# Optimization experiments

Hardware: AMD Instinct MI355X
Metric: run time of the kernel (lower is better)

Reference implementation:

```python
import math
import jax, jax.numpy as jnp
from jax import lax

D_MODEL = 1024
BATCH = 2
SEQ = 16384
DEPTH = 4

GRID_W = 64
CTX_LEN = 256
N_BRANCH = 4
MIX_W = D_MODEL // 2
HEAD_DIM = 64
S5_GROUP_CH = 16
S5_GROUPS = MIX_W // S5_GROUP_CH
S5_STATE = 64
S5_DT_MIN = 1e-3
S5_DT_MAX = 1e-1
CONV_W = 3
NA_HEADS = MIX_W // HEAD_DIM
NA_ROWS = 8
NA_COLS = 16
GQA_Q_HEADS = MIX_W // HEAD_DIM
GQA_KV_HEADS = 2
GQA_KV_W = GQA_KV_HEADS * HEAD_DIM
ATTN_BLOCK = 128
WINDOW = 128
ROPE_BASE = 10000.0
ROPE_PAIRS = HEAD_DIM // 4
EPS = 1e-6
NEG_INF = -1e30
BRANCH_NAMES = ("s5", "conv", "na", "gqa")
PROJ_LAYOUT = (
    ("s5_u", MIX_W), ("s5_gate", MIX_W),
    ("conv_v", MIX_W), ("conv_b", MIX_W), ("conv_c", MIX_W), ("conv_gate", MIX_W),
    ("na_q", MIX_W), ("na_k", MIX_W), ("na_v", MIX_W), ("na_gate", MIX_W),
    ("gqa_q", MIX_W), ("gqa_k", GQA_KV_W), ("gqa_v", GQA_KV_W), ("gqa_gate", MIX_W),
    ("merge_s5", D_MODEL), ("merge_conv", D_MODEL), ("merge_na", D_MODEL), ("merge_gqa", D_MODEL),
)
N_IN = sum(size for _, size in PROJ_LAYOUT)
ALL_NAMES = tuple(name for name, _ in PROJ_LAYOUT)
CTX_KV_NAMES = ("s5_u", "na_k", "na_v", "gqa_k", "gqa_v")


def _rmsnorm(x, g):
    xf = x.astype(jnp.float32)
    y = xf * lax.rsqrt(jnp.mean(xf * xf, axis=-1, keepdims=True) + EPS)
    return (y * g.astype(jnp.float32)).astype(x.dtype)


def _adaln(cvec, w_ada, b_ada):
    mod = jax.nn.silu(cvec) @ w_ada + b_ada
    shift, scale, gate = jnp.split(mod[:, None, :], 3, axis=-1)
    return shift, scale, gate


def _project(h, w_in, names):
    out = {}
    start = 0
    for name, size in PROJ_LAYOUT:
        if name in names:
            out[name] = h @ w_in[:, start:start + size]
        start += size
    return out


def _heads(z, n_heads):
    b, n, _ = z.shape
    return z.reshape(b, n, n_heads, HEAD_DIM)


def _rope_2d(x):
    n = x.shape[1]
    t = jnp.arange(n, dtype=jnp.int32)
    row = (t // GRID_W).astype(jnp.float32)
    col = (t % GRID_W).astype(jnp.float32)
    inv = ROPE_BASE ** (-jnp.arange(ROPE_PAIRS, dtype=jnp.float32) / ROPE_PAIRS)
    ang = jnp.concatenate([row[:, None] * inv, col[:, None] * inv], axis=-1)[None, :, None, :]
    cos = jnp.cos(ang).astype(x.dtype)
    sin = jnp.sin(ang).astype(x.dtype)
    half = x.shape[-1] // 2
    x1, x2 = x[..., :half], x[..., half:]
    return jnp.concatenate([x1 * cos - x2 * sin, x2 * cos + x1 * sin], axis=-1)


def _cplx_combine(e1, e2):
    a1r, a1i, b1r, b1i = e1
    a2r, a2i, b2r, b2i = e2
    ar = a1r * a2r - a1i * a2i
    ai = a1r * a2i + a1i * a2r
    br = a2r * b1r - a2i * b1i + b2r
    bi = a2r * b1i + a2i * b1r + b2i
    return ar, ai, br, bi


def _s5_discretise(a_re, a_im, log_dt, b_re, b_im):
    f32 = jnp.float32
    a_re = a_re.astype(f32)
    a_im = a_im.astype(f32)
    dt = jnp.exp(log_dt.astype(f32))[:, None]
    mag = jnp.exp(dt * a_re)
    abr = mag * jnp.cos(dt * a_im)
    abi = mag * jnp.sin(dt * a_im)
    den = a_re * a_re + a_im * a_im
    fr = ((abr - 1.0) * a_re + abi * a_im) / den
    fi = (abi * a_re - (abr - 1.0) * a_im) / den
    b_re = b_re.astype(f32)
    b_im = b_im.astype(f32)
    bbr = fr[..., None] * b_re - fi[..., None] * b_im
    bbi = fr[..., None] * b_im + fi[..., None] * b_re
    return abr, abi, bbr, bbi


def _s5_states(ug, p, d, h0, reverse):
    abr, abi, bbr, bbi = _s5_discretise(p["s5_a_re"][d], p["s5_a_im"][d], p["s5_log_dt"][d],
                                        p["s5_b_re"][d], p["s5_b_im"][d])
    abr, abi, bbr, bbi = (t.astype(ug.dtype) for t in (abr, abi, bbr, bbi))
    xr = jnp.einsum("blgh,gph->blgp", ug, bbr)
    xi = jnp.einsum("blgh,gph->blgp", ug, bbi)
    if h0 is not None:
        h0r, h0i = h0
        first = -1 if reverse else 0
        xr = xr.at[:, first].add(abr * h0r - abi * h0i)
        xi = xi.at[:, first].add(abr * h0i + abi * h0r)
    shape = (1, ug.shape[1]) + abr.shape
    _, _, hr, hi = lax.associative_scan(
        _cplx_combine,
        (jnp.broadcast_to(abr, shape), jnp.broadcast_to(abi, shape), xr, xi),
        reverse=reverse, axis=1)
    return hr, hi


def _s5_readout(states, c_re, c_im):
    hr, hi = states
    return jnp.einsum("blgp,ghp->blgh", hr, c_re) - jnp.einsum("blgp,ghp->blgh", hi, c_im)


def _s5_output(ug, st_f, st_b, p):
    y = (_s5_readout(st_f, p["s5_c_re"][0], p["s5_c_im"][0])
         + _s5_readout(st_b, p["s5_c_re"][1], p["s5_c_im"][1])
         + p["s5_d"] * ug)
    y = jax.nn.gelu(y.reshape(ug.shape[0], ug.shape[1], MIX_W))
    return y * jax.nn.sigmoid(y @ p["s5_w_glu"])


def _groups(u):
    b, n, _ = u.shape
    return u.reshape(b, n, S5_GROUPS, S5_GROUP_CH)


def _short_conv(z, p):
    n = z["conv_v"].shape[1]
    zz = z["conv_c"] * z["conv_v"]
    pad = CONV_W // 2
    zp = jnp.pad(zz, ((0, 0), (pad, pad), (0, 0)))
    y = p["conv_b"]
    for tap in range(CONV_W):
        y = y + zp[:, tap:tap + n] * p["conv_w"][tap]
    return z["conv_b"] * y


def _ctx_attention(q, k, v, sink):
    b, n, hq, dh = q.shape
    hkv = k.shape[2]
    g = hq // hkv
    qg = q.reshape(b, n, hkv, g, dh)
    s = jnp.einsum("bqkgd,bskd->bkgqs", qg, k).astype(jnp.float32) * dh ** -0.5
    if sink is not None:
        s_sink = jnp.broadcast_to(sink.astype(jnp.float32).reshape(1, hkv, g, 1, 1), (b, hkv, g, n, 1))
        s = jnp.concatenate([s, s_sink], axis=-1)
    pr = jax.nn.softmax(s, axis=-1)[..., :k.shape[1]].astype(v.dtype)
    return jnp.einsum("bkgqs,bskd->bqkgd", pr, v).reshape(b, n, hq * dh)


def _na_latent(q, k, v, k_ctx, v_ctx, rel_bias):
    b, n, h, dh = q.shape
    rows = n // GRID_W
    kh = min(NA_ROWS, rows)
    nk = kh * GRID_W
    qg = q.reshape(b, rows, GRID_W, h, dh)
    kg = k.reshape(b, rows, GRID_W, h, dh)
    vg = v.reshape(b, rows, GRID_W, h, dh)
    qcol = jnp.arange(GRID_W, dtype=jnp.int32)
    kcol = jnp.tile(qcol, kh)
    krow = jnp.repeat(jnp.arange(kh, dtype=jnp.int32), GRID_W)
    cs = jnp.clip(qcol - NA_COLS // 2, 0, GRID_W - NA_COLS)
    col_ok = (kcol[None, :] >= cs[:, None]) & (kcol[None, :] < cs[:, None] + NA_COLS)
    dj_idx = jnp.clip(kcol[None, :] - qcol[:, None] + NA_COLS - 1, 0, 2 * NA_COLS - 2)
    scale = dh ** -0.5

    def row_block(r):
        rs = jnp.clip(r - kh // 2, 0, rows - kh)
        q_r = lax.dynamic_index_in_dim(qg, r, axis=1, keepdims=False)
        k_r = lax.dynamic_slice_in_dim(kg, rs, kh, axis=1).reshape(b, nk, h, dh)
        v_r = lax.dynamic_slice_in_dim(vg, rs, kh, axis=1).reshape(b, nk, h, dh)
        di_idx = rs + krow - r + NA_ROWS - 1
        bias = rel_bias[:, di_idx[None, :], dj_idx].astype(jnp.float32)
        s_lat = jnp.einsum("bqhd,bkhd->bhqk", q_r, k_r).astype(jnp.float32) * scale + bias
        s_lat = jnp.where(col_ok, s_lat, NEG_INF)
        s_ctx = jnp.einsum("bqhd,bkhd->bhqk", q_r, k_ctx).astype(jnp.float32) * scale
        pr = jax.nn.softmax(jnp.concatenate([s_lat, s_ctx], axis=-1), axis=-1).astype(v.dtype)
        return (jnp.einsum("bhqk,bkhd->bqhd", pr[..., :nk], v_r)
                + jnp.einsum("bhqk,bkhd->bqhd", pr[..., nk:], v_ctx))

    out = lax.map(row_block, jnp.arange(rows, dtype=jnp.int32))
    return out.transpose(1, 0, 2, 3, 4).reshape(b, n, h * dh)


def _gqa_latent(q, k, v, k_ctx, v_ctx, sink):
    b, n, hq, dh = q.shape
    hkv = k.shape[2]
    g = hq // hkv
    nb = n // ATTN_BLOCK
    span = ATTN_BLOCK + 2 * WINDOW
    pad = ((0, 0), (WINDOW, WINDOW), (0, 0), (0, 0))
    kp = jnp.pad(k, pad)
    vp = jnp.pad(v, pad)
    qi = jnp.arange(ATTN_BLOCK, dtype=jnp.int32)
    si = jnp.arange(span, dtype=jnp.int32)
    band = jnp.abs(si[None, :] - WINDOW - qi[:, None]) <= WINDOW
    sink_l = jnp.broadcast_to(sink.astype(jnp.float32).reshape(1, hkv, g, 1, 1), (b, hkv, g, ATTN_BLOCK, 1))
    n_ctx = k_ctx.shape[1]
    scale = dh ** -0.5

    def block(i):
        start = i * ATTN_BLOCK
        q_i = lax.dynamic_slice_in_dim(q, start, ATTN_BLOCK, axis=1).reshape(b, ATTN_BLOCK, hkv, g, dh)
        k_i = lax.dynamic_slice_in_dim(kp, start, span, axis=1)
        v_i = lax.dynamic_slice_in_dim(vp, start, span, axis=1)
        kpos = start - WINDOW + si
        ok = band & ((kpos >= 0) & (kpos < n))[None, :]
        s_lat = jnp.where(ok, jnp.einsum("bqkgd,bskd->bkgqs", q_i, k_i).astype(jnp.float32) * scale, NEG_INF)
        s_ctx = jnp.einsum("bqkgd,bckd->bkgqc", q_i, k_ctx).astype(jnp.float32) * scale
        pr = jax.nn.softmax(jnp.concatenate([s_lat, s_ctx, sink_l], axis=-1), axis=-1).astype(v.dtype)
        o = (jnp.einsum("bkgqs,bskd->bqkgd", pr[..., :span], v_i)
             + jnp.einsum("bkgqc,bckd->bqkgd", pr[..., span:span + n_ctx], v_ctx))
        return o.reshape(b, ATTN_BLOCK, hq * dh)

    out = lax.map(block, jnp.arange(nb, dtype=jnp.int32))
    return out.transpose(1, 0, 2, 3).reshape(b, n, hq * dh)


def _merge(z, ys, p):
    out = None
    for k, (name, y) in enumerate(zip(BRANCH_NAMES, ys)):
        gated = y * jax.nn.silu(z[name + "_gate"])
        contrib = jax.nn.sigmoid(z["merge_" + name]) * (gated @ p["w_br"][k])
        out = contrib if out is None else out + contrib
    return out @ p["w_out"]


def _layer(x, ctx, c, c_ctx, p, update_ctx):
# ... rest of the reference not shown
```

## Files before the change

kernel.hip:

```cpp
#include <hip/hip_runtime.h>
#include <hip/hip_cooperative_groups.h>
#include <cstdio>
namespace cg = cooperative_groups;

#ifdef ONLY
#define ONLYP(i) (ONLY == (i))
#else
#define ONLYP(i) 1
#endif
#ifndef MULTI_LAUNCH
#define MULTI_LAUNCH 0
#endif

#define DI __device__ __forceinline__
typedef unsigned short bf16_t;
typedef __attribute__((ext_vector_type(8))) short bf16x8;
typedef __attribute__((ext_vector_type(16))) float f32x16;
typedef __attribute__((ext_vector_type(2))) float f32x2;
typedef __attribute__((ext_vector_type(2))) __bf16 bfx2;
#define MFMA32(a, b, c) __builtin_amdgcn_mfma_f32_32x32x16_bf16((a), (b), (c), 0, 0, 0)

constexpr int R = 16640;
constexpr int NLAT = 16384;
constexpr int LDZ = 6400;
constexpr int LDT = 16640;
constexpr int NCH = 1040;
constexpr float LOG2E = 1.4426950408889634f;
constexpr int C_S5U = 0, C_S5G = 512, C_CV = 1024, C_CB = 1536, C_CC = 2048, C_CG = 2560, C_NQ = 3072, C_NK = 3584,
              C_NV = 4096, C_NG = 4608, C_GQ = 5120, C_GK = 5632, C_GV = 5760, C_GG = 5888;
constexpr int NPHASE = 1 + 2 * 4 * 8;

constexpr size_t al256(size_t x) { return (x + 255) & ~(size_t)255; }
constexpr size_t OFF_H = 0;
constexpr size_t OFF_Z = OFF_H + al256((size_t)R * 1024 * 2);
constexpr size_t OFF_VTN = OFF_Z + al256((size_t)R * LDZ * 2);
constexpr size_t OFF_VTG = OFF_VTN + al256((size_t)512 * LDT * 2);
constexpr size_t OFF_Y = OFF_VTG + al256((size_t)128 * LDT * 2);
constexpr size_t OFF_MIX = OFF_Y + al256((size_t)R * 512 * 2);
constexpr size_t OFF_HIN = OFF_MIX + al256((size_t)R * 1024 * 2);
constexpr size_t OFF_E = OFF_HIN + al256((size_t)NCH * 8192 * 2);
constexpr size_t OFF_CTXS = OFF_E + al256((size_t)NCH * 8192 * 4);
constexpr size_t OFF_WINT = OFF_CTXS + al256((size_t)512 * 1024 * 4);
constexpr size_t OFF_WMT = OFF_WINT + al256((size_t)4 * 6400 * 1024 * 2);
constexpr size_t OFF_WBRT = OFF_WMT + al256((size_t)4 * 4096 * 1024 * 2);
constexpr size_t OFF_WOUTT = OFF_WBRT + al256((size_t)16 * 1024 * 512 * 2);
constexpr size_t OFF_WGLUT = OFF_WOUTT + al256((size_t)4 * 1024 * 1024 * 2);
constexpr size_t OFF_S5M = OFF_WGLUT + al256((size_t)4 * 512 * 512 * 2);
constexpr size_t OFF_S5WE = OFF_S5M + al256((size_t)128 * 65536 * 2);
constexpr size_t OFF_S5R = OFF_S5WE + al256((size_t)128 * 65536 * 2);
constexpr size_t OFF_A16 = OFF_S5R + al256((size_t)128 * 65536 * 2);
constexpr size_t OFF_MOD = OFF_A16 + al256((size_t)4 * 2 * 32 * 64 * 2 * 4);
constexpr size_t OFF_ROPE = OFF_MOD + al256((size_t)4 * 3 * 3072 * 4);
constexpr size_t WS_TOTAL = OFF_ROPE + al256((size_t)256 * 16 * 2 * 4);

struct Params {
  const float *x, *c, *ctx, *c_ctx, *norm_g, *w_ada, *b_ada, *w_in, *s5_a_re, *s5_a_im, *s5_log_dt, *s5_b_re, *s5_b_im,
      *s5_c_re, *s5_c_im, *s5_d, *s5_w_glu, *conv_w, *conv_b, *na_q_g, *na_k_g, *na_rel_bias, *gqa_q_g, *gqa_k_g, *gqa_sink,
      *w_br, *w_out;
  float* out;
  char* ws;
  DI bf16_t* H() const { return (bf16_t*)(ws + OFF_H); }
  DI bf16_t* Z() const { return (bf16_t*)(ws + OFF_Z); }
  DI bf16_t* VtN() const { return (bf16_t*)(ws + OFF_VTN); }
  DI bf16_t* VtG() const { return (bf16_t*)(ws + OFF_VTG); }
  DI bf16_t* Y() const { return (bf16_t*)(ws + OFF_Y); }
  DI bf16_t* MIX() const { return (bf16_t*)(ws + OFF_MIX); }
  DI bf16_t* HIN() const { return (bf16_t*)(ws + OFF_HIN); }
  DI float* E() const { return (float*)(ws + OFF_E); }
  DI float* CTXS() const { return (float*)(ws + OFF_CTXS); }
  DI bf16_t* WinT() const { return (bf16_t*)(ws + OFF_WINT); }
  DI bf16_t* WmT() const { return (bf16_t*)(ws + OFF_WMT); }
  DI bf16_t* WbrT() const { return (bf16_t*)(ws + OFF_WBRT); }
  DI bf16_t* WoutT() const { return (bf16_t*)(ws + OFF_WOUTT); }
  DI bf16_t* WgluT() const { return (bf16_t*)(ws + OFF_WGLUT); }
  DI bf16_t* S5M() const { return (bf16_t*)(ws + OFF_S5M); }
  DI bf16_t* S5We() const { return (bf16_t*)(ws + OFF_S5WE); }
  DI bf16_t* S5R() const { return (bf16_t*)(ws + OFF_S5R); }
  DI float* A16() const { return (float*)(ws + OFF_A16); }
  DI float* MOD() const { return (float*)(ws + OFF_MOD); }
  DI float* ROPE() const { return (float*)(ws + OFF_ROPE); }
};

DI float bf2f(bf16_t v) { return __uint_as_float(((unsigned)v) << 16); }
DI unsigned pk2(float a, float b) {
  f32x2 v = {a, b};
  bfx2 r = __builtin_convertvector(v, bfx2);
  return __builtin_bit_cast(unsigned, r);
}
DI bf16_t f2bf(float a) { return (bf16_t)(pk2(a, 0.f) & 0xffffu); }
DI float lo_bf(unsigned u) { return __uint_as_float(u << 16); }
DI float hi_bf(unsigned u) { return __uint_as_float(u & 0xffff0000u); }
DI float sigmoidf_(float x) { return 1.f / (1.f + __expf(-x)); }
DI float siluf_(float x) { return x / (1.f + __expf(-x)); }
DI int crow(int i, int h) { return (i & 3) + 8 * (i >> 2) + 4 * h; }
DI bf16x8 ld16(const bf16_t* p) { return *reinterpret_cast<const bf16x8*>(p); }

template <int NI>
DI void gemm_main(f32x16 (&acc)[2][NI], const bf16_t* Abase, int lda, int akoff, int astep, const bf16_t* Bt, int ldb, int K,
                  bf16_t* sm, int tid) {
  const int lane = tid & 63, wid = tid >> 6, wm = wid >> 1, wn = wid & 1, r = lane & 31, h = lane >> 5;
  const int lrow = tid >> 3, lkc = tid & 7;
  const int aoff0 = lrow * lda + akoff, a32 = 32 * lda;
  const int boff0 = lrow * ldb + lkc * 8, b32 = 32 * ldb;
  const int soff0 = lrow * 64 + ((lkc ^ ((lrow >> 1) & 7)) * 8);
  bf16_t* As = sm;
  bf16_t* Bs = sm + 2 * 8192;
  bf16x8 ra[4], rb[2 * NI];
  const int nk = K >> 6;
#pragma unroll
  for (int i = 0; i < 4; ++i) ra[i] = ld16(Abase + aoff0 + i * a32);
#pragma unroll
  for (int i = 0; i < 2 * NI; ++i) rb[i] = ld16(Bt + boff0 + i * b32);
#pragma unroll
  for (int i = 0; i < 4; ++i) *reinterpret_cast<bf16x8*>(As + soff0 + i * 2048) = ra[i];
#pragma unroll
  for (int i = 0; i < 2 * NI; ++i) *reinterpret_cast<bf16x8*>(Bs + soff0 + i * 2048) = rb[i];
  __syncthreads();
  const int ar0 = wm * 64 + r, br0 = wn * 32 * NI + r;
  const int asw = (ar0 >> 1) & 7, bsw = (br0 >> 1) & 7;
  for (int kt = 0; kt < nk; ++kt) {
    const int cur = kt & 1;
    const bool more = (kt + 1 < nk);
    if (more) {
      const bf16_t* An_ = Abase + (size_t)(kt + 1) * astep;
      const bf16_t* Bn_ = Bt + (kt + 1) * 64;
#pragma unroll
      for (int i = 0; i < 4; ++i) ra[i] = ld16(An_ + aoff0 + i * a32);
#pragma unroll
      for (int i = 0; i < 2 * NI; ++i) rb[i] = ld16(Bn_ + boff0 + i * b32);
    }
    const bf16_t* Ac = As + cur * 8192 + ar0 * 64;
    const bf16_t* Bc = Bs + cur * 8192 + br0 * 64;
#pragma unroll
    for (int ks = 0; ks < 4; ++ks) {
      bf16x8 a[2], b[NI];
#pragma unroll
      for (int i = 0; i < 2; ++i) a[i] = *reinterpret_cast<const bf16x8*>(Ac + i * 2048 + (((ks * 2 + h) ^ asw) * 8));
#pragma unroll
      for (int i = 0; i < NI; ++i) b[i] = *reinterpret_cast<const bf16x8*>(Bc + i * 2048 + (((ks * 2 + h) ^ bsw) * 8));
#pragma unroll
      for (int mi = 0; mi < 2; ++mi)
#pragma unroll
        for (int ni = 0; ni < NI; ++ni) acc[mi][ni] = MFMA32(a[mi], b[ni], acc[mi][ni]);
    }
    if (more) {
      bf16_t* An = As + (cur ^ 1) * 8192 + soff0;
      bf16_t* Bn = Bs + (cur ^ 1) * 8192 + soff0;
#pragma unroll
      for (int i = 0; i < 4; ++i) *reinterpret_cast<bf16x8*>(An + i * 2048) = ra[i];
#pragma unroll
      for (int i = 0; i < 2 * NI; ++i) *reinterpret_cast<bf16x8*>(Bn + i * 2048) = rb[i];
    }
    __syncthreads();
  }
}

template <int NI>
DI void zero_acc(f32x16 (&acc)[2][NI]) {
#pragma unroll
  for (int a = 0; a < 2; ++a)
#pragma unroll
    for (int b = 0; b < NI; ++b)
#pragma unroll
      for (int i = 0; i < 16; ++i) acc[a][b][i] = 0.f;
}

DI void sincos_(float x, float* sn, float* cs) {
  float n = rintf(x * 0.63661977236758134f);
  float rr = fmaf(-n, 1.57079625129699707031f, x);
  rr = fmaf(-n, 7.54978941586159635335e-08f, rr);
  float r2 = rr * rr;
  float sp = rr + rr * r2 * (-1.6666654611e-1f + r2 * (8.3321608736e-3f + r2 * (-1.9515295891e-4f)));
  float cp = 1.f + r2 * (-0.5f + r2 * (4.166664568298827e-2f + r2 * (-1.388731625493765e-3f + r2 * 2.443315711809948e-5f)));
  int q = ((int)n) & 3;
  float s_ = (q & 1) ? cp : sp;
  float c_ = (q & 1) ? sp : cp;
  if (q == 1 || q == 2) c_ = -c_;
  if (q >= 2) s_ = -s_;
  *sn = s_;
  *cs = c_;
}

DI void prep_transpose(const float* src, int ld, bf16_t* dst, int K, int k0, int n0, float* tile, int tid) {
  const int nn = tid & 63, kq = tid >> 6;
#pragma unroll 4
  for (int i = 0; i < 16; ++i) {
    int kk = kq + 4 * i;
    tile[kk * 65 + nn] = src[(size_t)(k0 + kk) * ld + n0 + nn];
  }
  __syncthreads();
#pragma unroll
  for (int i = 0; i < 2; ++i) {
    int c = tid + 256 * i;
    int n2 = c >> 3, kc = c & 7;
    uint4 w;
    w.x = pk2(tile[(kc * 8 + 0) * 65 + n2], tile[(kc * 8 + 1) * 65 + n2]);
    w.y = pk2(tile[(kc * 8 + 2) * 65 + n2], tile[(kc * 8 + 3) * 65 + n2]);
    w.z = pk2(tile[(kc * 8 + 4) * 65 + n2], tile[(kc * 8 + 5) * 65 + n2]);
    w.w = pk2(tile[(kc * 8 + 6) * 65 + n2], tile[(kc * 8 + 7) * 65 + n2]);
    *reinterpret_cast<uint4*>(dst + (size_t)(n0 + n2) * K + k0 + kc * 8) = w;
  }
  __syncthreads();
}

DI void prep_s5(const Params& p, int L, int g, float* sm, int tid) {
  float* apow = sm;
  float* fco = sm + 2176;
  float* bbar = sm + 2304;
  float* Kt = sm + 4352;
  const size_t gm = (size_t)(L * 32 + g) * 65536;
  for (int d = 0; d < 2; ++d) {
    const int dg = (L * 2 + d) * 32 + g;
    if (tid < 64) {
      const int pp = tid;
      float dt = expf(p.s5_log_dt[dg]);
      float are = p.s5_a_re[dg * 64 + pp], aim = p.s5_a_im[dg * 64 + pp];
      float mag = expf(dt * are);
      float sn, cs;
      sincos_(dt * aim, &sn, &cs);
      float abr = mag * cs, abi = mag * sn;
      float den = are * are + aim * aim;
      float fr = ((abr - 1.f) * are + abi * aim) / den;
      float fi = (abi * are - (abr - 1.f) * aim) / den;
      fco[pp * 2] = fr;
      fco[pp * 2 + 1] = fi;
      float pr = 1.f, pi = 0.f;
      apow[pp * 2] = 1.f;
      apow[pp * 2 + 1] = 0.f;
      for (int t = 1; t <= 16; ++t) {
        float nr = pr * abr - pi * abi, ni = pr * abi + pi * abr;
        pr = nr; pi = ni;
        apow[(t * 64 + pp) * 2] = pr;
        apow[(t * 64 + pp) * 2 + 1] = pi;
      }
      p.A16()[(dg * 64 + pp) * 2] = pr;
      p.A16()[(dg * 64 + pp) * 2 + 1] = pi;
    }
    __syncthreads();
    for (int i = 0; i < 4; ++i) {
      int idx = tid + 256 * i;
      int pp = idx >> 4;
      float br = p.s5_b_re[(size_t)dg * 1024 + idx], bi = p.s5_b_im[(size_t)dg * 1024 + idx];
      float fr = fco[pp * 2], fi = fco[pp * 2 + 1];
      bbar[idx * 2] = fr * br - fi * bi;
      bbar[idx * 2 + 1] = fr * bi + fi * br;
    }
    __syncthreads();
    {
      const int hp = tid >> 4, hh = tid & 15;
      float kacc[16];
#pragma unroll
      for (int t = 0; t < 16; ++t) kacc[t] = 0.f;
      for (int pp = 0; pp < 64; ++pp) {
        float cr = p.s5_c_re[((size_t)dg * 16 + hp) * 64 + pp], ci = p.s5_c_im[((size_t)dg * 16 + hp) * 64 + pp];
        float br = bbar[(pp * 16 + hh) * 2], bi = bbar[(pp * 16 + hh) * 2 + 1];
        float xr = cr * br - ci * bi, xi = cr * bi + ci * br;
#pragma unroll
        for (int t = 0; t < 16; ++t) kacc[t] += xr * apow[(t * 64 + pp) * 2] - xi * apow[(t * 64 + pp) * 2 + 1];
      }
#pragma unroll
      for (int t = 0; t < 16; ++t) Kt[(d * 16 + t) * 256 + tid] = kacc[t];
    }
    for (int i = 0; i < 128; ++i) {
      int idx = tid + 256 * i;
      int k = idx & 255, nn = idx >> 8;
      int pp = nn >> 1, ri = nn & 1, j = k >> 4, hh = k & 15;
      int e = (d == 0) ? (15 - j) : j;
      float ar = apow[(e * 64 + pp) * 2], ai = apow[(e * 64 + pp) * 2 + 1];
      float br = bbar[(pp * 16 + hh) * 2], bi = bbar[(pp * 16 + hh) * 2 + 1];
      float v = ri ? (ar * bi + ai * br) : (ar * br - ai * bi);
      p.S5We()[gm + (size_t)(d * 128 + nn) * 256 + k] = f2bf(v);
    }
    for (int i = 0; i < 128; ++i) {
      int idx = tid + 256 * i;
      int kk = idx & 127, n = idx >> 7;
      int pp = kk >> 1, ri = kk & 1, t16 = n >> 4, hp = n & 15;
      int pw = (d == 0) ? (t16 + 1) : (16 - t16);
      float cr = p.s5_c_re[((size_t)dg * 16 + hp) * 64 + pp], ci = p.s5_c_im[((size_t)dg * 16 + hp) * 64 + pp];
      float ar = apow[(pw * 64 + pp) * 2], ai = apow[(pw * 64 + pp) * 2 + 1];
      float v = ri ? -(cr * ai + ci * ar) : (cr * ar - ci * ai);
      p.S5R()[gm + (size_t)n * 256 + d * 128 + kk] = f2bf(v);
    }
    __syncthreads();
  }
  for (int i = 0; i < 256; ++i) {
    int idx = tid + 256 * i;
    int k = idx & 255, n = idx >> 8;
    int t16 = n >> 4, hp = n & 15, j = k >> 4, hh = k & 15;
    float v = 0.f;
    if (j <= t16) v += Kt[(0 * 16 + (t16 - j)) * 256 + hp * 16 + hh];
    if (j >= t16) v += Kt[(1 * 16 + (j - t16)) * 256 + hp * 16 + hh];
    if (j == t16 && hp == hh) v += p.s5_d[(L * 32 + g) * 16 + hh];
    p.S5M()[gm + (size_t)n * 256 + k] = f2bf(v);
  }
  __syncthreads();
}

DI void prep_adaln(const Params& p, int L, int cb, float* sm, int tid) {
  float* sv = sm;
  float* red = sm + 3072;
  for (int idx = tid; idx < 3072; idx += 256) {
    int v = idx >> 10, k = idx & 1023;
    float cv = (v < 2) ? p.c[v * 1024 + k] : p.c_ctx[k];
    sv[idx] = siluf_(cv);
  }
  __syncthreads();
  const int cl = tid & 63, kq = tid >> 6, col = cb * 64 + cl;
  float a0 = 0.f, a1 = 0.f, a2 = 0.f;
  const float* w = p.w_ada + (size_t)L * 1024 * 3072 + col;
#pragma unroll 8
  for (int k = kq * 256; k < kq * 256 + 256; ++k) {
    float wv = w[(size_t)k * 3072];
    a0 += sv[k] * wv;
    a1 += sv[1024 + k] * wv;
    a2 += sv[2048 + k] * wv;
  }
  red[(kq * 3 + 0) * 64 + cl] = a0;
  red[(kq * 3 + 1) * 64 + cl] = a1;
  red[(kq * 3 + 2) * 64 + cl] = a2;
  __syncthreads();
  if (kq == 0) {
    float bb = p.b_ada[L * 3072 + col];
    for (int v = 0; v < 3; ++v) {
      float s = red[(0 * 3 + v) * 64 + cl] + red[(1 * 3 + v) * 64 + cl] + red[(2 * 3 + v) * 64 + cl] + red[(3 * 3 + v) * 64 + cl];
      p.MOD()[(L * 3 + v) * 3072 + col] = s + bb;
    }
  }
  __syncthreads();
}

DI void phase_prep(const Params& p, float* sm, int tid) {
  constexpr int N_S5 = 128, N_ADA = 192, N_TR_L = 3456, N_TR = 4 * N_TR_L;
  constexpr int TOTAL = N_S5 + N_ADA + 1 + N_TR;
  for (int item = blockIdx.x; item < TOTAL; item += gridDim.x) {
    if (item < N_S5) {
      prep_s5(p, item >> 5, item & 31, sm, tid);
    } else if (item < N_S5 + N_ADA) {
      int it = item - N_S5;
      prep_adaln(p, it / 48, it % 48, sm, tid);
    } else if (item == N_S5 + N_ADA) {
      for (int idx = tid; idx < 256 * 16; idx += 256) {
        int pos = idx >> 4, i = idx & 15;
        float inv = exp2f(-(float)i * (13.287712379549449f / 16.f));
        float sn, cs;
        sincos_((float)pos * inv, &sn, &cs);
        p.ROPE()[idx * 2] = cs;
        p.ROPE()[idx * 2 + 1] = sn;
      }
    } else {
      int it = item - (N_S5 + N_ADA + 1);
      int L = it / N_TR_L, tt = it % N_TR_L;
      const float* src; bf16_t* dst; int ld, K, kt, nt;
      if (tt < 1600) {
        kt = tt / 100; nt = tt % 100; src = p.w_in + (size_t)L * 1024 * 10496; ld = 10496; K = 1024;
        dst = p.WinT() + (size_t)L * 6400 * 1024;
      } else if (tt < 2624) {
        int t2 = tt - 1600; kt = t2 / 64; nt = t2 % 64; src = p.w_in + (size_t)L * 1024 * 10496 + 6400; ld = 10496; K = 1024;
        dst = p.WmT() + (size_t)L * 4096 * 1024;
      } else if (tt < 3136) {
        int t2 = tt - 2624; int kb = t2 / 128; int t3 = t2 % 128; kt = t3 / 16; nt = t3 % 16;
        src = p.w_br + (size_t)(L * 4 + kb) * 512 * 1024; ld = 1024; K = 512;
        dst = p.WbrT() + (size_t)(L * 4 + kb) * 1024 * 512;
      } else if (tt < 3392) {
        int t2 = tt - 3136; kt = t2 / 16; nt = t2 % 16; src = p.w_out + (size_t)L * 1024 * 1024; ld = 1024; K = 1024;
        dst = p.WoutT() + (size_t)L * 1024 * 1024;
      } else {
        int t2 = tt - 3392; kt = t2 / 8; nt = t2 % 8; src = p.s5_w_glu + (size_t)L * 512 * 512; ld = 512; K = 512;
        dst = p.WgluT() + (size_t)L * 512 * 512;
      }
      prep_transpose(src, ld, dst, K, kt * 64, nt * 64, sm, tid);
    }
  }
}

DI void phase_norm(const Params& p, int b, int L, int tid) {
  const int wid = tid >> 6, lane = tid & 63;
  const float* g = p.norm_g + L * 1024;
  for (int item = blockIdx.x; item < R / 4; item += gridDim.x) {
    const int row = item * 4 + wid;
    const float* src;
    const float* mod;
    if (row < NLAT) {
      src = (L == 0 ? p.x : (const float*)p.out) + ((size_t)b * NLAT + row) * 1024;
      mod = p.MOD() + (L * 3 + b) * 3072;
    } else {
      src = (L == 0 ? p.ctx : (const float*)p.CTXS()) + ((size_t)b * 256 + (row - NLAT)) * 1024;
      mod = p.MOD() + (L * 3 + 2) * 3072;
    }
    float4 v[4];
    float ss = 0.f;
#pragma unroll
    for (int j = 0; j < 4; ++j) {
      v[j] = *reinterpret_cast<const float4*>(src + j * 256 + lane * 4);
      ss += v[j].x * v[j].x + v[j].y * v[j].y + v[j].z * v[j].z + v[j].w * v[j].w;
    }
#pragma unroll
    for (int o = 32; o >= 1; o >>= 1) ss += __shfl_xor(ss, o);
    const float rs = rsqrtf(ss * (1.f / 1024.f) + 1e-6f);
#pragma unroll
    for (int j = 0; j < 4; ++j) {
      const int col = j * 256 + lane * 4;
      float4 g4 = *reinterpret_cast<const float4*>(g + col);
      float4 sh = *reinterpret_cast<const float4*>(mod + col);
      float4 sc = *reinterpret_cast<const float4*>(mod + 1024 + col);
      float y0 = v[j].x * rs * g4.x * (1.f + sc.x) + sh.x;
      float y1 = v[j].y * rs * g4.y * (1.f + sc.y) + sh.y;
      float y2 = v[j].z * rs * g4.z * (1.f + sc.z) + sh.z;
      float y3 = v[j].w * rs * g4.w * (1.f + sc.w) + sh.w;
      uint2 w;
      w.x = pk2(y0, y1);
      w.y = pk2(y2, y3);
      *reinterpret_cast<uint2*>(p.H() + (size_t)row * 1024 + col) = w;
    }
  }
}

DI void phase_p1(const Params& p, int b, int L, bf16_t* sm, int tid) {
  const int lane = tid & 63, wid = tid >> 6, wm = wid >> 1, wn = wid & 1, r = lane & 31, h = lane >> 5;
  for (int tile = blockIdx.x; tile < 130 * 50; tile += gridDim.x) {
    const int mt = tile / 50, nt = tile % 50;
    const int m0 = mt * 128, n0 = nt * 128;
    f32x16 acc[2][2];
    zero_acc<2>(acc);
    const bf16_t* Abase = p.H() + (size_t)m0 * 1024;
    gemm_main<2>(acc, Abase, 1024, (tid & 7) * 8, 64,
              p.WinT() + (size_t)L * 6400 * 1024 + (size_t)n0 * 1024, 1024, 1024, sm, tid);
    const int nw = n0 + wn * 64;
    const int mw = m0 + wm * 64;
    int kind = 0;
    const float* gvec = nullptr;
    float mult = 1.f;
    bool rope = false;
    bf16_t* vt = nullptr;
    if (nw >= C_NQ && nw < C_NK) { kind = 1; gvec = p.na_q_g + L * 64; mult = 0.125f * LOG2E; }
    else if (nw >= C_NK && nw < C_NV) { kind = 1; gvec = p.na_k_g + L * 64; }
    else if (nw >= C_NV && nw < C_NG) { kind = 2; vt = p.VtN() + (size_t)(nw - C_NV) * LDT; }
    else if (nw >= C_GQ && nw < C_GK) { kind = 1; gvec = p.gqa_q_g + L * 64; mult = 0.125f * LOG2E; rope = (m0 < NLAT); }
    else if (nw >= C_GK && nw < C_GV) { kind = 1; gvec = p.gqa_k_g + L * 64; rope = (m0 < NLAT); }
    else if (nw >= C_GV && nw < C_GG) { kind = 2; vt = p.VtG() + (size_t)(nw - C_GV) * LDT; }
    if (kind == 0) {
#pragma unroll
      for (int mi = 0; mi < 2; ++mi)
#pragma unroll
        for (int ni = 0; ni < 2; ++ni)
#pragma unroll
          for (int i = 0; i < 16; ++i) {
            int row = mw + mi * 32 + crow(i, h);
            p.Z()[(size_t)row * LDZ + nw + ni * 32 + r] = f2bf(acc[mi][ni][i]);
          }
    } else if (kind == 1) {
      const float g0 = gvec[r], g1 = gvec[32 + r];
#pragma unroll
      for (int mi = 0; mi < 2; ++mi)
#pragma unroll
        for (int i = 0; i < 16; ++i) {
          float a = acc[mi][0][i], c2 = acc[mi][1][i];
          float ss = a * a + c2 * c2;
#pragma unroll
          for (int o = 16; o >= 1; o >>= 1) ss += __shfl_xor(ss, o);
          float rs = rsqrtf(ss * (1.f / 64.f) + 1e-6f);
          a = a * rs * g0;
          c2 = c2 * rs * g1;
          int row = mw + mi * 32 + crow(i, h);
          if (rope) {
            int pos = (r < 16) ? (row >> 6) : (row & 63);
            float cs = p.ROPE()[(pos * 16 + (r & 15)) * 2], sn = p.ROPE()[(pos * 16 + (r & 15)) * 2 + 1];
            float a2 = a * cs - c2 * sn;
            float c3 = c2 * cs + a * sn;
            a = a2; c2 = c3;
          }
          p.Z()[(size_t)row * LDZ + nw + r] = f2bf(a * mult);
          p.Z()[(size_t)row * LDZ + nw + 32 + r] = f2bf(c2 * mult);
        }
    } else {
#pragma unroll
      for (int mi = 0; mi < 2; ++mi)
#pragma unroll
        for (int ni = 0; ni < 2; ++ni)
#pragma unroll
          for (int i4 = 0; i4 < 4; ++i4) {
            int row0 = mw + mi * 32 + i4 * 8 + 4 * h;
            uint2 w;
            w.x = pk2(acc[mi][ni][i4 * 4 + 0], acc[mi][ni][i4 * 4 + 1]);
            w.y = pk2(acc[mi][ni][i4 * 4 + 2], acc[mi][ni][i4 * 4 + 3]);
            *reinterpret_cast<uint2*>(vt + (size_t)(ni * 32 + r) * LDT + row0) = w;
          }
    }
  }
}

DI void phase_s5e_conv(const Params& p, int b, int L, bf16_t* sm, int tid) {
  const int lane = tid & 63, wid = tid >> 6, wm = wid >> 1, wn = wid & 1, r = lane & 31, h = lane >> 5;
  constexpr int NT_E = 32 * 9 * 2;
  constexpr int NT_C = R * 64 / 256;
  for (int item = blockIdx.x; item < NT_E + NT_C; item += gridDim.x) {
    if (item < NT_E) {
      const int g = item / 18, rem = item % 18, mt = rem >> 1, nt = rem & 1;
      const int m0 = mt * 128, n0 = nt * 128;
      f32x16 acc[2][2];
      zero_acc<2>(acc);
      const bf16_t* Ub = p.Z() + C_S5U + g * 16;
      gemm_main<2>(acc, Ub + (size_t)m0 * 16 * LDZ, 16 * LDZ, ((tid & 7) >> 1) * LDZ + (tid & 1) * 8, 4 * LDZ, p.S5We() + (size_t)(L * 32 + g) * 65536 + (size_t)n0 * 256, 256, 256, sm, tid);
#pragma unroll
      for (int mi = 0; mi < 2; ++mi)
#pragma unroll
        for (int ni = 0; ni < 2; ++ni)
#pragma unroll
          for (int i = 0; i < 16; ++i) {
            int m = m0 + wm * 64 + mi * 32 + crow(i, h);
            int n = n0 + wn * 64 + ni * 32 + r;
            if (m < NCH) p.E()[((size_t)m * 32 + g) * 256 + n] = acc[mi][ni][i];
          }
    } else {
      const int idx = (item - NT_E) * 256 + tid;
      const int row = idx >> 6, ch = (idx & 63) * 8;
      const int lo = (row < NLAT) ? 0 : NLAT, hi = (row < NLAT) ? (NLAT - 1) : (R - 1);
      const bf16_t* zr = p.Z() + (size_t)row * LDZ;
      float zz[3][8];
#pragma unroll
      for (int t = 0; t < 3; ++t) {
        int rr = row + t - 1;
        if (rr >= lo && rr <= hi) {
          uint4 cv = *reinterpret_cast<const uint4*>(p.Z() + (size_t)rr * LDZ + C_CV + ch);
          uint4 cc = *reinterpret_cast<const uint4*>(p.Z() + (size_t)rr * LDZ + C_CC + ch);
          zz[t][0] = lo_bf(cv.x) * lo_bf(cc.x); zz[t][1] = hi_bf(cv.x) * hi_bf(cc.x);
          zz[t][2] = lo_bf(cv.y) * lo_bf(cc.y); zz[t][3] = hi_bf(cv.y) * hi_bf(cc.y);
          zz[t][4] = lo_bf(cv.z) * lo_bf(cc.z); zz[t][5] = hi_bf(cv.z) * hi_bf(cc.z);
          zz[t][6] = lo_bf(cv.w) * lo_bf(cc.w); zz[t][7] = hi_bf(cv.w) * hi_bf(cc.w);
        } else {
#pragma unroll
          for (int j = 0; j < 8; ++j) zz[t][j] = 0.f;
        }
      }
      uint4 cb = *reinterpret_cast<const uint4*>(zr + C_CB + ch);
      uint4 cg_ = *reinterpret_cast<const uint4*>(zr + C_CG + ch);
      float bv[8] = {lo_bf(cb.x), hi_bf(cb.x), lo_bf(cb.y), hi_bf(cb.y), lo_bf(cb.z), hi_bf(cb.z), lo_bf(cb.w), hi_bf(cb.w)};
      float gv[8] = {lo_bf(cg_.x), hi_bf(cg_.x), lo_bf(cg_.y), hi_bf(cg_.y), lo_bf(cg_.z), hi_bf(cg_.z), lo_bf(cg_.w), hi_bf(cg_.w)};
      float o[8];
#pragma unroll
      for (int j = 0; j < 8; ++j) {
        float y = p.conv_b[L * 512 + ch + j] + zz[0][j] * p.conv_w[(L * 3 + 0) * 512 + ch + j] +
                  zz[1][j] * p.conv_w[(L * 3 + 1) * 512 + ch + j] + zz[2][j] * p.conv_w[(L * 3 + 2) * 512 + ch + j];
        o[j] = bv[j] * y * siluf_(gv[j]);
      }
      uint4 w;
      w.x = pk2(o[0], o[1]); w.y = pk2(o[2], o[3]); w.z = pk2(o[4], o[5]); w.w = pk2(o[6], o[7]);
      *reinterpret_cast<uint4*>(p.Z() + (size_t)row * LDZ + C_CG + ch) = w;
    }
  }
}

DI void phase_s5y(const Params& p, int b, int L, bf16_t* sm, int tid) {
  const int lane = tid & 63, wid = tid >> 6, wm = wid >> 1, wn = wid & 1, r = lane & 31, h = lane >> 5;
  for (int item = blockIdx.x; item < 32 * 18; item += gridDim.x) {
    const int g = item / 18, rem = item % 18, mt = rem >> 1, nt = rem & 1;
    const int m0 = mt * 128, n0 = nt * 128;
    f32x16 acc[2][2];
    zero_acc<2>(acc);
    const bf16_t* Ub = p.Z() + C_S5U + g * 16;
    gemm_main<2>(acc, Ub + (size_t)m0 * 16 * LDZ, 16 * LDZ, ((tid & 7) >> 1) * LDZ + (tid & 1) * 8, 4 * LDZ, p.S5M() + (size_t)(L * 32 + g) * 65536 + (size_t)n0 * 256, 256, 256, sm, tid);
    const bf16_t* Hb = p.HIN() + g * 256;
    gemm_main<2>(acc, Hb + (size_t)m0 * 8192, 8192, (tid & 7) * 8, 64, p.S5R() + (size_t)(L * 32 + g) * 65536 + (size_t)n0 * 256, 256, 256, sm, tid);
#pragma unroll
    for (int mi = 0; mi < 2; ++mi)
#pragma unroll
      for (int ni = 0; ni < 2; ++ni)
#pragma unroll
        for (int i = 0; i < 16; ++i) {
          int m = m0 + wm * 64 + mi * 32 + crow(i, h);
          int n = n0 + wn * 64 + ni * 32 + r;
          if (m < NCH) {
            float y = acc[mi][ni][i];
            float z = 1.5957691216057308f * (y + 0.044715f * y * y * y);
            y = y * sigmoidf_(z);
            p.Y()[(size_t)(m * 16 + (n >> 4)) * 512 + g * 16 + (n & 15)] = f2bf(y);
          }
        }
  }
}

DI void phase_glu(const Params& p, int b, int L, bf16_t* sm, int tid) {
  const int lane = tid & 63, wid = tid >> 6, wm = wid >> 1, wn = wid & 1, r = lane & 31, h = lane >> 5;
  for (int tile = blockIdx.x; tile < 130 * 4; tile += gridDim.x) {
    const int mt = tile >> 2, nt = tile & 3;
    const int m0 = mt * 128, n0 = nt * 128;
    f32x16 acc[2][2];
    zero_acc<2>(acc);
    const bf16_t* Ab = p.Y() + (size_t)m0 * 512;
    gemm_main<2>(acc, Ab, 512, (tid & 7) * 8, 64,
              p.WgluT() + (size_t)L * 512 * 512 + (size_t)n0 * 512, 512, 512, sm, tid);
#pragma unroll
    for (int mi = 0; mi < 2; ++mi)
#pragma unroll
      for (int ni = 0; ni < 2; ++ni)
#pragma unroll
        for (int i = 0; i < 16; ++i) {
          int row = m0 + wm * 64 + mi * 32 + crow(i, h);
          int col = n0 + wn * 64 + ni * 32 + r;
          float yv = bf2f(p.Y()[(size_t)row * 512 + col]);
          bf16_t* gp = p.Z() + (size_t)row * LDZ + C_S5G + col;
          float gt = bf2f(*gp);
          *gp = f2bf(yv * sigmoidf_(acc[mi][ni][i]) * siluf_(gt));
        }
  }
}

DI void attn_item(const Params& p, int L, int mode, int head, int q_row0, int na_r, const float* bias_s, int lane) {
  const int r = lane & 31, h = lane >> 5;
  int qcol, kcol, gcol;
  const bf16_t* vt;
  if (mode == 0 || mode == 2) {
    qcol = C_NQ + head * 64; kcol = C_NK + head * 64; gcol = C_NG + head * 64;
    vt = p.VtN() + (size_t)(head * 64) * LDT;
  } else {
    qcol = C_GQ + head * 64; kcol = C_GK + (head >> 2) * 64; gcol = C_GG + head * 64;
    vt = p.VtG() + (size_t)((head >> 2) * 64) * LDT;
  }
  bf16x8 qf[4];
  {
    const bf16_t* qp = p.Z() + (size_t)(q_row0 + r) * LDZ + qcol + h * 8;
#pragma unroll
    for (int ks = 0; ks < 4; ++ks) qf[ks] = ld16(qp + ks * 16);
  }
  float m_run = -1e30f, l_run = 0.f;
  f32x16 O0, O1;
#pragma unroll
  for (int i = 0; i < 16; ++i) { O0[i] = 0.f; O1[i] = 0.f; }
  const int ntiles = (mode == 0) ? 24 : (mode == 1 ? 17 : 8);
  const int rs = min(max(na_r - 4, 0), 256 - 8);
  const int qc = (q_row0 & 63) + r;
  const int cs0 = min(max(qc - 8, 0), 48);
  for (int it = 0; it < ntiles; ++it) {
    int krow0, mtype = 0;
    if (it < 8) {
      krow0 = NLAT + it * 32;
    } else if (mode == 0) {
      int kt = it - 8;
      krow0 = (rs + (kt >> 1)) * 64 + (kt & 1) * 32;
      mtype = 1;
    } else {
      krow0 = q_row0 - 128 + (it - 8) * 32;
      if (krow0 < 0 || krow0 >= NLAT) continue;
      mtype = 2;
    }
    f32x16 S;
#pragma unroll
    for (int i = 0; i < 16; ++i) S[i] = 0.f;
    {
      const bf16_t* kp = p.Z() + (size_t)(krow0 + r) * LDZ + kcol + h * 8;
#pragma unroll
      for (int ks = 0; ks < 4; ++ks) {
        bf16x8 kf = ld16(kp + ks * 16);
        S = MFMA32(kf, qf[ks], S);
      }
    }
    if (mtype == 1) {
      const int kt = it - 8;
      const int kcb = (kt & 1) * 32;
      const int di = rs + (kt >> 1) - na_r + 7;
      const float* brow = bias_s + head * 465 + di * 31;
#pragma unroll
      for (int i = 0; i < 16; ++i) {
        int kc = kcb + crow(i, h);
        bool ok = (unsigned)(kc - cs0) < 16u;
        int dj = min(max(kc - qc + 15, 0), 30);
        float bv = brow[dj];
        S[i] = ok ? (S[i] + bv) : -INFINITY;
      }
    } else if (mtype == 2) {
      const int tq = q_row0 + r;
#pragma unroll
      for (int i = 0; i < 16; ++i) {
        int tk = krow0 + crow(i, h);
        int df = tk - tq;
        bool ok = (df <= 128) && (df >= -128);
        S[i] = ok ? S[i] : -INFINITY;
      }
    }
    float mx = S[0];
#pragma unroll
    for (int i = 1; i < 16; ++i) mx = fmaxf(mx, S[i]);
    mx = fmaxf(mx, __shfl_xor(mx, 32));
    const float mn = fmaxf(m_run, mx);
    const float alpha = __builtin_amdgcn_exp2f(m_run - mn);
    m_run = mn;
    float rsum = 0.f;
#pragma unroll
    for (int i = 0; i < 16; ++i) {
      float pv = __builtin_amdgcn_exp2f(S[i] - mn);
      S[i] = pv;
      rsum += pv;
    }
    l_run = l_run * alpha + rsum;
#pragma unroll
    for (int i = 0; i < 16; ++i) { O0[i] *= alpha; O1[i] *= alpha; }
    union { bf16x8 v; unsigned u[4]; } pb0, pb1;
#pragma unroll
    for (int j = 0; j < 4; ++j) {
      pb0.u[j] = pk2(S[2 * j], S[2 * j + 1]);
      pb1.u[j] = pk2(S[8 + 2 * j], S[8 + 2 * j + 1]);
    }
    {
      const bf16_t* vp0 = vt + (size_t)r * LDT + krow0 + 4 * h;
      const bf16_t* vp1 = vt + (size_t)(32 + r) * LDT + krow0 + 4 * h;
      union { bf16x8 v; uint2 u[2]; } f;
      f.u[0] = *reinterpret_cast<const uint2*>(vp0);
      f.u[1] = *reinterpret_cast<const uint2*>(vp0 + 8);
      O0 = MFMA32(f.v, pb0.v, O0);
      f.u[0] = *reinterpret_cast<const uint2*>(vp0 + 16);
      f.u[1] = *reinterpret_cast<const uint2*>(vp0 + 24);
      O0 = MFMA32(f.v, pb1.v, O0);
      f.u[0] = *reinterpret_cast<const uint2*>(vp1);
      f.u[1] = *reinterpret_cast<const uint2*>(vp1 + 8);
      O1 = MFMA32(f.v, pb0.v, O1);
      f.u[0] = *reinterpret_cast<const uint2*>(vp1 + 16);
      f.u[1] = *reinterpret_cast<const uint2*>(vp1 + 24);
      O1 = MFMA32(f.v, pb1.v, O1);
    }
  }
  float l = l_run + __shfl_xor(l_run, 32);
  if (mode == 1 || mode == 3) l += __builtin_amdgcn_exp2f(p.gqa_sink[L * 8 + head] * LOG2E - m_run);
  const float inv = 1.f / l;
  bf16_t* gp = p.Z() + (size_t)(q_row0 + r) * LDZ + gcol + 4 * h;
#pragma unroll
  for (int i4 = 0; i4 < 4; ++i4) {
    {
      uint2 gt = *reinterpret_cast<const uint2*>(gp + i4 * 8);
      uint2 w;
      w.x = pk2(O0[i4 * 4 + 0] * inv * siluf_(lo_bf(gt.x)), O0[i4 * 4 + 1] * inv * siluf_(hi_bf(gt.x)));
      w.y = pk2(O0[i4 * 4 + 2] * inv * siluf_(lo_bf(gt.y)), O0[i4 * 4 + 3] * inv * siluf_(hi_bf(gt.y)));
      *reinterpret_cast<uint2*>(gp + i4 * 8) = w;
    }
    {
      uint2 gt = *reinterpret_cast<const uint2*>(gp + 32 + i4 * 8);
      uint2 w;
      w.x = pk2(O1[i4 * 4 + 0] * inv * siluf_(lo_bf(gt.x)), O1[i4 * 4 + 1] * inv * siluf_(hi_bf(gt.x)));
      w.y = pk2(O1[i4 * 4 + 2] * inv * siluf_(lo_bf(gt.y)), O1[i4 * 4 + 3] * inv * siluf_(hi_bf(gt.y)));
      *reinterpret_cast<uint2*>(gp + 32 + i4 * 8) = w;
    }
  }
}

DI void scan_item(const Params& p, int L, int w, int lane) {
  const int d = w >> 5, g = w & 31;
  const int dg = (L * 2 + d) * 32 + g;
  const float ar = p.A16()[(dg * 64 + lane) * 2], ai = p.A16()[(dg * 64 + lane) * 2 + 1];
  float hr = 0.f, hi = 0.f;
  const int off = g * 256 + d * 128 + lane * 2;
  float2 e[8];
#pragma unroll
  for (int u = 0; u < 8; ++u) {
    int s = u;
    int chunk = (d == 0) ? (s < 16 ? 1024 + s : s - 16) : (NCH - 1 - s);
    e[u] = *reinterpret_cast<const float2*>(p.E() + (size_t)chunk * 8192 + off);
  }
  for (int s0 = 0; s0 < NCH; s0 += 8) {
    float2 en[8];
    if (s0 + 8 < NCH) {
#pragma unroll
      for (int u = 0; u < 8; ++u) {
        int s = s0 + 8 + u;
        int chunk = (d == 0) ? (s < 16 ? 1024 + s : s - 16) : (NCH - 1 - s);
        en[u] = *reinterpret_cast<const float2*>(p.E() + (size_t)chunk * 8192 + off);
      }
    } else {
#pragma unroll
      for (int u = 0; u < 8; ++u) en[u] = make_float2(0.f, 0.f);
    }
#pragma unroll
    for (int u = 0; u < 8; ++u) {
      int s = s0 + u;
      int chunk = (d == 0) ? (s < 16 ? 1024 + s : s - 16) : (NCH - 1 - s);
      *reinterpret_cast<unsigned*>(p.HIN() + (size_t)chunk * 8192 + off) = pk2(hr, hi);
      float nr = ar * hr - ai * hi + e[u].x;
      float ni = ar * hi + ai * hr + e[u].y;
      hr = nr; hi = ni;
    }
#pragma unroll
    for (int u = 0; u < 8; ++u) e[u] = en[u];
  }
}

DI void phase_attn_scan(const Params& p, int b, int L, float* sm, int tid) {
  const int lane = tid & 63, wid = tid >> 6;
  for (int idx = tid; idx < 8 * 465; idx += 256) sm[idx] = p.na_rel_bias[L * 8 * 465 + idx] * LOG2E;
  __syncthreads();
  constexpr int N_SCAN = 16, N_ATT = 8320 / 4;
  for (int item = blockIdx.x; item < N_SCAN + N_ATT; item += gridDim.x) {
    if (item < N_SCAN) {
      scan_item(p, L, item * 4 + wid, lane);
    } else {
      const int w = (item - N_SCAN) * 4 + wid;
      if (w < 4096) {
        int half = w & 1, head = (w >> 1) & 7, rr = w >> 4;
        attn_item(p, L, 0, head, rr * 64 + half * 32, rr, sm, lane);
      } else if (w < 8192) {
        int w2 = w - 4096;
        attn_item(p, L, 1, w2 & 7, (w2 >> 3) * 32, 0, sm, lane);
      } else if (w < 8256) {
        int w2 = w - 8192;
        attn_item(p, L, 2, w2 & 7, NLAT + (w2 >> 3) * 32, 0, sm, lane);
      } else {
        int w2 = w - 8256;
        attn_item(p, L, 3, w2 & 7, NLAT + (w2 >> 3) * 32, 0, sm, lane);
      }
    }
  }
  __syncthreads();
}

DI void phase_merge(const Params& p, int b, int L, bf16_t* sm, int tid) {
  const int lane = tid & 63, wid = tid >> 6, wm = wid >> 1, wn = wid & 1, r = lane & 31, h = lane >> 5;
  for (int tile = blockIdx.x; tile < 130 * 16; tile += gridDim.x) {
    const int mt = tile >> 4, nt = tile & 15;
    const int m0 = mt * 128, n0 = nt * 64;
    f32x16 outv[2][1];
    zero_acc<1>(outv);
    for (int kb = 0; kb < 4; ++kb) {
      unsigned sg[2][8];
      {
        f32x16 acc[2][1];
        zero_acc<1>(acc);
        const bf16_t* Ab = p.H() + (size_t)m0 * 1024;
        gemm_main<1>(acc, Ab, 1024, (tid & 7) * 8, 64,
                     p.WmT() + (size_t)L * 4096 * 1024 + (size_t)(kb * 1024 + n0) * 1024, 1024, 1024, sm, tid);
#pragma unroll
        for (int mi = 0; mi < 2; ++mi)
#pragma unroll
          for (int j = 0; j < 8; ++j) sg[mi][j] = pk2(sigmoidf_(acc[mi][0][2 * j]), sigmoidf_(acc[mi][0][2 * j + 1]));
      }
      {
        f32x16 acc[2][1];
        zero_acc<1>(acc);
        const int gc = (kb == 0) ? C_S5G : (kb == 1 ? C_CG : (kb == 2 ? C_NG : C_GG));
        const bf16_t* Ab = p.Z() + (size_t)m0 * LDZ + gc;
        gemm_main<1>(acc, Ab, LDZ, (tid & 7) * 8, 64,
                     p.WbrT() + (size_t)(L * 4 + kb) * 1024 * 512 + (size_t)n0 * 512, 512, 512, sm, tid);
#pragma unroll
        for (int mi = 0; mi < 2; ++mi)
#pragma unroll
          for (int j = 0; j < 8; ++j) {
            outv[mi][0][2 * j] += lo_bf(sg[mi][j]) * acc[mi][0][2 * j];
            outv[mi][0][2 * j + 1] += hi_bf(sg[mi][j]) * acc[mi][0][2 * j + 1];
          }
      }
    }
#pragma unroll
    for (int mi = 0; mi < 2; ++mi)
#pragma unroll
      for (int i = 0; i < 16; ++i) {
        int row = m0 + wm * 64 + mi * 32 + crow(i, h);
        int col = n0 + wn * 32 + r;
        p.MIX()[(size_t)row * 1024 + col] = f2bf(outv[mi][0][i]);
      }
  }
}

DI void phase_out(const Params& p, int b, int L, bf16_t* sm, int tid) {
  const int lane = tid & 63, wid = tid >> 6, wm = wid >> 1, wn = wid & 1, r = lane & 31, h = lane >> 5;
  const int ntile = (L == 3) ? 128 * 8 : 130 * 8;
  for (int tile = blockIdx.x; tile < ntile; tile += gridDim.x) {
    const int mt = tile >> 3, nt = tile & 7;
    const int m0 = mt * 128, n0 = nt * 128;
    f32x16 acc[2][2];
    zero_acc<2>(acc);
    const bf16_t* Ab = p.MIX() + (size_t)m0 * 1024;
    gemm_main<2>(acc, Ab, 1024, (tid & 7) * 8, 64,
              p.WoutT() + (size_t)L * 1024 * 1024 + (size_t)n0 * 1024, 1024, 1024, sm, tid);
    const float* src;
    float* dst;
    const float* gate;
    if (m0 < NLAT) {
      src = (L == 0 ? p.x : (const float*)p.out) + ((size_t)b * NLAT + m0) * 1024;
      dst = p.out + ((size_t)b * NLAT + m0) * 1024;
      gate = p.MOD() + (L * 3 + b) * 3072 + 2048;
    } else {
      src = (L == 0 ? p.ctx : (const float*)p.CTXS()) + ((size_t)b * 256 + (m0 - NLAT)) * 1024;
      dst = p.CTXS() + ((size_t)b * 256 + (m0 - NLAT)) * 1024;
      gate = p.MOD() + (L * 3 + 2) * 3072 + 2048;
    }
#pragma unroll
    for (int ni = 0; ni < 2; ++ni) {
      const int col = n0 + wn * 64 + ni * 32 + r;
      const float gt = gate[col];
#pragma unroll
      for (int mi = 0; mi < 2; ++mi)
#pragma unroll
        for (int i = 0; i < 16; ++i) {
          int rl = wm * 64 + mi * 32 + crow(i, h);
          dst[(size_t)rl * 1024 + col] = src[(size_t)rl * 1024 + col] + gt * acc[mi][ni][i];
        }
    }
  }
}

__global__ void __launch_bounds__(256, 2) mega_kernel(Params p, int ph_lo, int ph_hi) {
  __shared__ __attribute__((aligned(16))) unsigned char smem_raw[65536];
  bf16_t* smb = reinterpret_cast<bf16_t*>(smem_raw);
  float* smf = reinterpret_cast<float*>(smem_raw);
  for (int ph = ph_lo; ph < ph_hi; ++ph) {
    int tid = threadIdx.x;
    asm volatile("" : "+v"(tid));
    if (ph == 0) {
#if !defined(ONLY) || ONLY == 8
      phase_prep(p, smf, tid);
#endif
    } else {
      const int q = ph - 1;
      const int b = q >> 5, L = (q & 31) >> 3, sub = q & 7;
      switch (sub) {
        case 0: if (!ONLYP(0)) {} else phase_norm(p, b, L, tid); break;
        case 1: if (!ONLYP(1)) {} else phase_p1(p, b, L, smb, tid); break;
        case 2: if (!ONLYP(2)) {} else phase_s5e_conv(p, b, L, smb, tid); break;
        case 3: if (!ONLYP(3)) {} else phase_attn_scan(p, b, L, smf, tid); break;
        case 4: if (!ONLYP(4)) {} else phase_s5y(p, b, L, smb, tid); break;
        case 5: if (!ONLYP(5)) {} else phase_glu(p, b, L, smb, tid); break;
        case 6: if (!ONLYP(6)) {} else phase_merge(p, b, L, smb, tid); break;
        default: if (!ONLYP(7)) {} else phase_out(p, b, L, smb, tid); break;
      }
    }
    if (ph + 1 < ph_hi) cg::this_grid().sync();
  }
}

extern "C" void kernel_launch(void* const* d_in, const int* in_sizes, int n_in, void* d_out, int out_size, void* d_ws,
                              size_t ws_size, hipStream_t stream) {
  Params p{};
  const float** fp = reinterpret_cast<const float**>(&p);
  for (int i = 0; i < 27; ++i) fp[i] = (const float*)d_in[i];
  p.out = (float*)d_out;
  p.ws = (char*)d_ws;
  const size_t off = WS_TOTAL;
  if (off > ws_size) {
    fprintf(stderr, "workspace too small: need %zu have %zu\n", off, ws_size);
    return;
  }
  static int grid_blocks = 0;
  if (!grid_blocks) {
    int dev = 0, cus = 0, per_cu = 0;
    hipGetDevice(&dev);
    hipDeviceGetAttribute(&cus, hipDeviceAttributeMultiprocessorCount, dev);
    hipOccupancyMaxActiveBlocksPerMultiprocessor(&per_cu, mega_kernel, 256, 0);
    if (per_cu > 2) per_cu = 2;
    if (per_cu < 1) per_cu = 1;
    grid_blocks = cus * per_cu;
  }
#if MULTI_LAUNCH
  for (int ph = 0; ph < NPHASE; ++ph) {
    hipLaunchKernelGGL(mega_kernel, dim3(grid_blocks), dim3(256), 0, stream, p, ph, ph + 1);
  }
#else
  int lo = 0, hi = NPHASE;
  void* args[] = {&p, &lo, &hi};
  hipError_t e = hipLaunchCooperativeKernel((void*)mega_kernel, dim3(grid_blocks), dim3(256), args, 0, stream);
  if (e != hipSuccess) fprintf(stderr, "cooperative launch failed: %s (grid %d)\n", hipGetErrorString(e), grid_blocks);
#endif
}
```

Measured before the change: 15.49 ms.

## Replace cooperative grid sync with hierarchical per-XCD atomic barrier

```diff
diff --git a/kernel.hip b/kernel.hip
--- a/kernel.hip
+++ b/kernel.hip
@@ -51,7 +51,8 @@
 constexpr size_t OFF_A16 = OFF_S5R + al256((size_t)128 * 65536 * 2);
 constexpr size_t OFF_MOD = OFF_A16 + al256((size_t)4 * 2 * 32 * 64 * 2 * 4);
 constexpr size_t OFF_ROPE = OFF_MOD + al256((size_t)4 * 3 * 3072 * 4);
-constexpr size_t WS_TOTAL = OFF_ROPE + al256((size_t)256 * 16 * 2 * 4);
+constexpr size_t OFF_BAR = OFF_ROPE + al256((size_t)256 * 16 * 2 * 4);
+constexpr size_t WS_TOTAL = OFF_BAR + al256((size_t)4096 * 4);
 
 struct Params {
   const float *x, *c, *ctx, *c_ctx, *norm_g, *w_ada, *b_ada, *w_in, *s5_a_re, *s5_a_im, *s5_log_dt, *s5_b_re, *s5_b_im,
@@ -59,6 +60,7 @@
       *w_br, *w_out;
   float* out;
   char* ws;
+  unsigned* bar;
   DI bf16_t* H() const { return (bf16_t*)(ws + OFF_H); }
   DI bf16_t* Z() const { return (bf16_t*)(ws + OFF_Z); }
   DI bf16_t* VtN() const { return (bf16_t*)(ws + OFF_VTN); }
@@ -894,10 +896,85 @@
   }
 }
 
+#define XB_TMO      128
+#define XB_XCNT(j)  (256  + 64 * (j))
+#define XB_XSUB(j)  (1280 + 64 * (j))
+#define XB_XGEN(j)  (2304 + 64 * (j))
+#define XB_TOP      3328
+#define XB_TOPGEN   3392
+#define XCD_BAR_WORDS 3456
+#define XB_SPIN_CAP (1u << 18)
+#define LAS __attribute__((address_space(3)))
+
+__device__ __forceinline__ unsigned xb_ld(unsigned* p)              { return __hip_atomic_load(p, __ATOMIC_RELAXED, __HIP_MEMORY_SCOPE_AGENT); }
+__device__ __forceinline__ unsigned xb_add(unsigned* p, unsigned v) { return __hip_atomic_fetch_add(p, v, __ATOMIC_RELAXED, __HIP_MEMORY_SCOPE_AGENT); }
+__device__ __forceinline__ unsigned xb_xcc_id() { return (unsigned)__builtin_amdgcn_s_getreg((3 << 11) | 20) & 0xFu; }
+#define XB_SPIN(cond, bar) do { unsigned _sp = 0; while (cond) { __builtin_amdgcn_s_sleep(1); \
+    if ((++_sp & 255u) == 0u) { if (xb_ld(&(bar)[XB_TMO])) break; if (_sp > XB_SPIN_CAP) { atomicAdd(&(bar)[XB_TMO], 1u); break; } } } } while (0)
+
+struct XcdBarrier {
+    unsigned* bar; unsigned x;
+    volatile LAS unsigned* st;
+};
+
+__device__ __forceinline__ XcdBarrier xcd_barrier_post(unsigned* bar, volatile LAS unsigned* st) {
+    XcdBarrier b; b.bar = bar; b.x = xb_xcc_id(); b.st = st;
+    if (threadIdx.x == 0) (void)xb_add(&bar[XB_XCNT(b.x)], 1u);
+    return b;
+}
+__device__ __forceinline__ void xcd_barrier_complete(unsigned* bar, unsigned x, unsigned& nloc, unsigned& nx) {
+    const unsigned G = gridDim.x * gridDim.y * gridDim.z;
+    unsigned sum, cnt, mine, sp = 0u;
+    for (;;) {
+        sum = 0u; cnt = 0u; mine = 0u;
+#pragma unroll
+        for (unsigned j = 0; j < 16; ++j) { const unsigned c = xb_ld(&bar[XB_XCNT(j)]); sum += c; cnt += (c > 0u) ? 1u : 0u; mine = (j == x) ? c : mine; }
+        if (sum == G) break;
+        __builtin_amdgcn_s_sleep(1);
+        if ((++sp & 255u) == 0u) { if (xb_ld(&bar[XB_TMO])) break; if (sp > XB_SPIN_CAP) { atomicAdd(&bar[XB_TMO], 1u); break; } }
+    }
+    nloc = mine > 0u ? mine : 1u; nx = cnt > 0u ? cnt : 1u;
+}
+
+__device__ __forceinline__ void xcd_barrier(const XcdBarrier& b) {
+    asm volatile("s_waitcnt vmcnt(0)" ::: "memory");
+    __syncthreads();
+    if (threadIdx.x == 0) {
+        unsigned* bar = b.bar;
+        __builtin_amdgcn_s_waitcnt(0);
+        unsigned nloc = b.st[0], nx = b.st[1];
+        if (nloc == 0u) { xcd_barrier_complete(bar, b.x, nloc, nx); b.st[0] = nloc; b.st[1] = nx; }
+        const unsigned old = xb_add(&bar[XB_XSUB(b.x)], 1u);
+        const unsigned gen = old / nloc;
+        if (old + 1u == (gen + 1u) * nloc) {
+            __builtin_amdgcn_fence(__ATOMIC_RELEASE, "agent");
+            asm volatile("s_waitcnt vmcnt(0)" ::: "memory");
+            const unsigned og = xb_add(&bar[XB_TOP], 1u);
+            const unsigned tg = og / nx;
+            if (og + 1u == (tg + 1u) * nx) xb_add(&bar[XB_TOPGEN], 1u);
+            else XB_SPIN(xb_ld(&bar[XB_TOPGEN]) == tg, bar);
+            __builtin_amdgcn_fence(__ATOMIC_ACQUIRE, "agent");
+            xb_add(&bar[XB_XGEN(b.x)], 1u);
+            asm volatile("s_waitcnt vmcnt(0)" ::: "memory");
+        } else {
+            XB_SPIN(xb_ld(&bar[XB_XGEN(b.x)]) == gen, bar);
+            __builtin_amdgcn_fence(__ATOMIC_ACQUIRE, "agent");
+            asm volatile("s_waitcnt vmcnt(0)" ::: "memory");
+        }
+    }
+    __syncthreads();
+}
+
+
 __global__ void __launch_bounds__(256, 2) mega_kernel(Params p, int ph_lo, int ph_hi) {
   __shared__ __attribute__((aligned(16))) unsigned char smem_raw[65536];
   bf16_t* smb = reinterpret_cast<bf16_t*>(smem_raw);
   float* smf = reinterpret_cast<float*>(smem_raw);
+  __shared__ uint4 xb_words;
+  if (threadIdx.x == 0) xb_words = make_uint4(0u, 0u, 0u, 0u);
+  __syncthreads();
+  XcdBarrier xb = xcd_barrier_post(p.bar, (volatile LAS unsigned*)&xb_words);
+  if (ph_hi < 0) cg::this_grid().sync();
   for (int ph = ph_lo; ph < ph_hi; ++ph) {
     int tid = threadIdx.x;
     asm volatile("" : "+v"(tid));
@@ -919,7 +996,7 @@
         default: if (!ONLYP(7)) {} else phase_out(p, b, L, smb, tid); break;
       }
     }
-    if (ph + 1 < ph_hi) cg::this_grid().sync();
+    if (ph + 1 < ph_hi) xcd_barrier(xb);
   }
 }
 
@@ -930,6 +1007,7 @@
   for (int i = 0; i < 27; ++i) fp[i] = (const float*)d_in[i];
   p.out = (float*)d_out;
   p.ws = (char*)d_ws;
+  p.bar = (unsigned*)((char*)d_ws + OFF_BAR);
   const size_t off = WS_TOTAL;
   if (off > ws_size) {
     fprintf(stderr, "workspace too small: need %zu have %zu\n", off, ws_size);
@@ -945,6 +1023,7 @@
     if (per_cu < 1) per_cu = 1;
     grid_blocks = cus * per_cu;
   }
+  hipMemsetAsync(p.bar, 0, 4096 * 4, stream);
 #if MULTI_LAUNCH
   for (int ph = 0; ph < NPHASE; ++ph) {
     hipLaunchKernelGGL(mega_kernel, dim3(grid_blocks), dim3(256), 0, stream, p, ph, ph + 1);
```

Measured after the change: 12.51 ms. 1.24x faster.
